# Kernel optimization log

Measured on AMD Instinct MI355X. Metric: run time of the kernel, lower is better.

## Reference

```python
import math
import jax, jax.numpy as jnp
from jax import lax
import numpy as np

D_MODEL = 2048
BATCH = 32
SEQ = 256
DEPTH = 4
DEC_BATCH = 8
DEC_SEQ = 2048
PAST_LEN = 512

GRID_W = 64
WIN_R = 8
WIN_C = 16
Q_BLOCK = 128
EPS = 1e-6
ROPE_BASE = 10000.0
N_EVEN = (DEPTH + 1) // 2
N_ODD = DEPTH // 2
NA_DIM = 128
NA_WIDTH = D_MODEL // 2
NA_HEADS = NA_WIDTH // NA_DIM
MLA_NOPE = 128
MLA_ROPE = 64
MLA_V = 128
MLA_WIDTH = D_MODEL // 2
MLA_HEADS = MLA_WIDTH // MLA_V
MLA_Q_LORA = D_MODEL // 4
MLA_KV_LORA = D_MODEL // 8
EVEN_SPLITS = (NA_WIDTH, NA_WIDTH, NA_WIDTH, NA_WIDTH, MLA_Q_LORA, MLA_KV_LORA, MLA_ROPE, MLA_WIDTH)
EVEN_IN = 4 * NA_WIDTH + MLA_Q_LORA + MLA_KV_LORA + MLA_ROPE + MLA_WIDTH
DIFF_HEADS = 8
DIFF_D = D_MODEL // (2 * DIFF_HEADS)
DIFF_WIDTH = 2 * DIFF_HEADS * DIFF_D
ODD_IN = 4 * DIFF_WIDTH
NA_SCALE = NA_DIM ** -0.5
MLA_SCALE = (MLA_NOPE + MLA_ROPE) ** -0.5
DIFF_SCALE = DIFF_D ** -0.5


def _split(x, sizes):
    out, start = [], 0
    for s in sizes:
        out.append(x[..., start:start + s])
        start += s
    return out


def rmsnorm(x, g):
    x32 = x.astype(jnp.float32)
    y = x32 * lax.rsqrt(jnp.mean(x32 * x32, axis=-1, keepdims=True) + EPS)
    return (y * g.astype(jnp.float32)).astype(x.dtype)


def modulation(cond, w_ada, b_ada):
    ada = (jax.nn.silu(cond) @ w_ada + b_ada)[:, None, :]
    return jnp.split(ada, 3, axis=-1)


def rope_1d(x, pos):
    half = x.shape[-1] // 2
    inv = ROPE_BASE ** (-jnp.arange(half, dtype=jnp.float32) / half)
    ang = pos.astype(jnp.float32)[:, None] * inv[None, :]
    cos = jnp.cos(ang)[:, None, :]
    sin = jnp.sin(ang)[:, None, :]
    x1 = x[..., :half].astype(jnp.float32)
    x2 = x[..., half:].astype(jnp.float32)
    return jnp.concatenate([x1 * cos - x2 * sin, x2 * cos + x1 * sin], axis=-1).astype(x.dtype)


def axial_rope(x, rows, cols):
    a = x.shape[-1] // 2
    return jnp.concatenate([rope_1d(x[..., :a], rows), rope_1d(x[..., a:], cols)], axis=-1)


def dense_attention(q, k, v, scale):
    B, Sq, H, d = q.shape
    nb = Sq // Q_BLOCK
    qb = q.reshape(B, nb, Q_BLOCK, H, d).transpose(1, 0, 2, 3, 4)

    def block(q_blk):
        s = jnp.einsum('bqhd,bkhd->bhqk', q_blk, k).astype(jnp.float32) * scale
        p = jax.nn.softmax(s, axis=-1).astype(v.dtype)
        return jnp.einsum('bhqk,bkhd->bqhd', p, v)

    o = lax.map(block, qb)
    return o.transpose(1, 0, 2, 3, 4).reshape(B, Sq, H, v.shape[-1])


def na_tables(rows):
    wr = min(WIN_R, rows)
    r = np.arange(rows)
    c = np.arange(GRID_W)
    rs = np.clip(r - wr // 2, 0, rows - wr)
    cs = np.clip(c - WIN_C // 2, 0, GRID_W - WIN_C)
    kr = rs[:, None] + np.arange(wr)[None, :]
    kc = cs[:, None] + np.arange(WIN_C)[None, :]
    key_idx = kr[:, None, :, None] * GRID_W + kc[None, :, None, :]
    dr = kr - r[:, None]
    dc = kc - c[:, None]
    bias_idx = (dr[:, None, :, None] + WIN_R - 1) * (2 * WIN_C - 1) + (dc[None, :, None, :] + WIN_C - 1)
    K = wr * WIN_C
    return (jnp.asarray(key_idx.reshape(rows, GRID_W, K), dtype=jnp.int32),
            jnp.asarray(bias_idx.reshape(rows, GRID_W, K), dtype=jnp.int32))


def na_latent(q, k, v, k_ctx, v_ctx, rpb):
    B, S, H, d = q.shape
    rows = S // GRID_W
    key_idx, bias_idx = na_tables(rows)
    rpb_flat = rpb.reshape(H, -1)
    qr = q.reshape(B, rows, GRID_W, H, d).transpose(1, 0, 2, 3, 4)

    def row_block(args):
        q_blk, kidx, bidx = args
        k_win = k[:, kidx]
        v_win = v[:, kidx]
        bias = rpb_flat[:, bidx].astype(jnp.float32)
        s_win = jnp.einsum('bqhd,bqkhd->bhqk', q_blk, k_win).astype(jnp.float32) * NA_SCALE + bias[None]
        s_ctx = jnp.einsum('bqhd,bkhd->bhqk', q_blk, k_ctx).astype(jnp.float32) * NA_SCALE
        p = jax.nn.softmax(jnp.concatenate([s_win, s_ctx], axis=-1), axis=-1).astype(v.dtype)
        K = kidx.shape[-1]
        return (jnp.einsum('bhqk,bqkhd->bqhd', p[..., :K], v_win)
                + jnp.einsum('bhqk,bkhd->bqhd', p[..., K:], v_ctx))

    o = lax.map(row_block, (qr, key_idx, bias_idx))
    return o.transpose(1, 0, 2, 3, 4).reshape(B, S, H, d)


def even_project(h, w_in, g_q, w_uq, g_kv):
    B, S, _ = h.shape
    qa, ka, va, ga, cq, ckv_raw, kpe, gb = _split(h @ w_in, EVEN_SPLITS)
    heads = lambda t: t.reshape(B, S, NA_HEADS, NA_DIM)
    q_mla = (rmsnorm(cq, g_q) @ w_uq).reshape(B, S, MLA_HEADS, MLA_NOPE + MLA_ROPE)
    ckv = rmsnorm(ckv_raw, g_kv)
    return heads(qa), heads(ka), heads(va), ga, q_mla, ckv, kpe, gb


def mla_kv(ckv, kpe, w_ukv):
    B, S, _ = ckv.shape
    kv = (ckv @ w_ukv).reshape(B, S, MLA_HEADS, MLA_NOPE + MLA_V)
    k = jnp.concatenate([kv[..., :MLA_NOPE],
                         jnp.broadcast_to(kpe[:, :, None, :], (B, S, MLA_HEADS, MLA_ROPE))], axis=-1)
    return k, kv[..., MLA_NOPE:]


def even_merge(oa, ga, ob, gb, w_out):
    B, S = ga.shape[:2]
    y = jnp.concatenate([oa.reshape(B, S, -1) * jax.nn.silu(ga),
                         ob.reshape(B, S, -1) * jax.nn.silu(gb)], axis=-1)
    return y @ w_out


def even_context(h, w_in, w_out, g_q, w_uq, g_kv, w_ukv):
    qa, ka, va, ga, q_mla, ckv, kpe, gb = even_project(h, w_in, g_q, w_uq, g_kv)
    oa = dense_attention(qa, ka, va, NA_SCALE)
    kb, vb = mla_kv(ckv, kpe, w_ukv)
    ob = dense_attention(q_mla, kb, vb, MLA_SCALE)
    return even_merge(oa, ga, ob, gb, w_out), (ka, va, ckv, kpe)


def even_latent(h, ctx_k, ctx_v, ctx_ckv, ctx_kpe, rows, cols, w_in, w_out, rpb, g_q, w_uq, g_kv, w_ukv):
    qa, ka, va, ga, q_mla, ckv, kpe, gb = even_project(h, w_in, g_q, w_uq, g_kv)
    oa = na_latent(qa, ka, va, ctx_k, ctx_v, rpb)
    q_mla = jnp.concatenate([q_mla[..., :MLA_NOPE], axial_rope(q_mla[..., MLA_NOPE:], rows, cols)], axis=-1)
    kpe = axial_rope(kpe[:, :, None, :], rows, cols)[:, :, 0, :]
    kb_lat, vb_lat = mla_kv(ckv, kpe, w_ukv)
    kb_ctx, vb_ctx = mla_kv(ctx_ckv, ctx_kpe, w_ukv)
    ob = dense_attention(q_mla, jnp.concatenate([kb_ctx, kb_lat], axis=1),
                         jnp.concatenate([vb_ctx, vb_lat], axis=1), MLA_SCALE)
    return even_merge(oa, ga, ob, gb, w_out)


def odd_project(h, w_in):
    B, S, _ = h.shape
    q, k, v, g = jnp.split(h @ w_in, 4, axis=-1)
    q = q.reshape(B, S, DIFF_HEADS, 2, DIFF_D)
    k = k.reshape(B, S, DIFF_HEADS, 2, DIFF_D)
    v = v.reshape(B, S, DIFF_HEADS, 2 * DIFF_D)
    return q, k, v, g


def diff_rope(t, rows, cols):
    B, S = t.shape[:2]
    return axial_rope(t.reshape(B, S, 2 * DIFF_HEADS, DIFF_D), rows, cols).reshape(B, S, DIFF_HEADS, 2, DIFF_D)


def diff_attend(q, k, v, g, lam_params, g_sub, lam_init, w_out):
    B, S = q.shape[:2]
    o1 = dense_attention(q[..., 0, :], k[..., 0, :], v, DIFF_SCALE)
    o2 = dense_attention(q[..., 1, :], k[..., 1, :], v, DIFF_SCALE)
    lp = lam_params.astype(jnp.float32)
    lam = jnp.exp(jnp.sum(lp[0] * lp[1])) - jnp.exp(jnp.sum(lp[2] * lp[3])) + lam_init
    o = rmsnorm(o1 - lam.astype(o1.dtype) * o2, g_sub) * (1.0 - lam_init)
    return (o.reshape(B, S, -1) * jax.nn.silu(g)) @ w_out


def odd_context(h, w_in, w_out, lam_params, g_sub, lam_init):
    B, S, _ = h.shape
    q, k, v, g = odd_project(h, w_in)
    y = diff_attend(q, k, v, g, lam_params, g_sub, lam_init, w_out)
    return y, (k.reshape(B, S, DIFF_HEADS, 2 * DIFF_D), v)


def odd_latent(h, ctx_k, ctx_v, rows, cols, w_in, w_out, lam_params, g_sub, lam_init):
    B, L = ctx_k.shape[:2]
    q, k, v, g = odd_project(h, w_in)
    q = diff_rope(q, rows, cols)
    k = diff_rope(k, rows, cols)
    k_all = jnp.concatenate([ctx_k.reshape(B, L, DIFF_HEADS, 2, DIFF_D), k], axis=1)
    v_all = jnp.concatenate([ctx_v, v], axis=1)
    return diff_attend(q, k_all, v_all, g, lam_params, g_sub, lam_init, w_out)


def setup_inputs(seed: int = 0) -> dict:
    key = jax.random.key(seed)
    ks = jax.random.split(key, 32)
    nrm = lambda k, shape, s: jax.random.normal(k, shape, jnp.float32) * s
    D = D_MODEL
    return {
        'x_prompt': nrm(ks[0], (BATCH, SEQ, D), 1.0),
        'x_sample': nrm(ks[1], (DEC_BATCH, DEC_SEQ, D), 1.0),
        'cache_na_k': nrm(ks[2], (DEC_BATCH, N_EVEN, PAST_LEN, NA_HEADS, NA_DIM), 1.0),
        'cache_na_v': nrm(ks[3], (DEC_BATCH, N_EVEN, PAST_LEN, NA_HEADS, NA_DIM), 1.0),
        'cache_mla_ckv': nrm(ks[4], (DEC_BATCH, N_EVEN, PAST_LEN, MLA_KV_LORA), 1.0),
        'cache_mla_kpe': nrm(ks[5], (DEC_BATCH, N_EVEN, PAST_LEN, MLA_ROPE), 1.0),
        'cache_diff_k': nrm(ks[6], (DEC_BATCH, N_ODD, PAST_LEN, DIFF_HEADS, 2 * DIFF_D), 1.0),
        'cache_diff_v': nrm(ks[7], (DEC_BATCH, N_ODD, PAST_LEN, DIFF_HEADS, 2 * DIFF_D), 1.0),
        'c': nrm(ks[8], (DEC_BATCH, D), 1.0),
        'c_ctx': nrm(ks[9], (D,), 1.0),
        'w_ada': nrm(ks[10], (DEPTH, D, 3 * D), 0.5 * D ** -0.5),
        'b_ada': nrm(ks[11], (DEPTH, 3 * D), 0.01),
        'g_pre': 1.0 + nrm(ks[12], (DEPTH, D), 0.01),
        'g_post': 1.0 + nrm(ks[13], (DEPTH, D), 0.01),
        'w_in_even': nrm(ks[14], (N_EVEN, D, EVEN_IN), D ** -0.5),
        'w_out_even': nrm(ks[15], (N_EVEN, NA_WIDTH + MLA_WIDTH, D), (NA_WIDTH + MLA_WIDTH) ** -0.5),
        'na_rpb': nrm(ks[16], (N_EVEN, NA_HEADS, 2 * WIN_R - 1, 2 * WIN_C - 1), 0.1),
        'mla_g_q': 1.0 + nrm(ks[17], (N_EVEN, MLA_Q_LORA), 0.01),
        'mla_w_uq': nrm(ks[18], (N_EVEN, MLA_Q_LORA, MLA_HEADS * (MLA_NOPE + MLA_ROPE)), MLA_Q_LORA ** -0.5),
        'mla_g_kv': 1.0 + nrm(ks[19], (N_EVEN, MLA_KV_LORA), 0.01),
        'mla_w_ukv': nrm(ks[20], (N_EVEN, MLA_KV_LORA, MLA_HEADS * (MLA_NOPE + MLA_V)), MLA_KV_LORA ** -0.5),
        'w_in_odd': nrm(ks[21], (N_ODD, D, ODD_IN), D ** -0.5),
        'w_out_odd': nrm(ks[22], (N_ODD, DIFF_WIDTH, D), DIFF_WIDTH ** -0.5),
        'diff_lambda': nrm(ks[23], (N_ODD, 4, DIFF_D), 0.1),
        'diff_g': 1.0 + nrm(ks[24], (N_ODD, 2 * DIFF_D), 0.01),
    }


def reference(x_prompt, x_sample, cache_na_k, cache_na_v, cache_mla_ckv, cache_mla_kpe, cache_diff_k,
              cache_diff_v, c, c_ctx, w_ada, b_ada, g_pre, g_post, w_in_even, w_out_even, na_rpb,
# ... rest of the reference not shown
```

## Files before the change

kernel.hip:

```cpp
#include <hip/hip_runtime.h>
#include <hip/hip_cooperative_groups.h>
#include <cstdio>
#include <cstdint>
namespace cg = cooperative_groups;

#define DI __device__ __forceinline__
typedef unsigned short bfu;
using bf16x8 = __attribute__((ext_vector_type(8))) short;
using s16x4  = __attribute__((ext_vector_type(4))) short;
using f32x16 = __attribute__((ext_vector_type(16))) float;
using f32x4  = __attribute__((ext_vector_type(4))) float;
using u32x4  = __attribute__((ext_vector_type(4))) unsigned;
using u32x2  = __attribute__((ext_vector_type(2))) unsigned;
typedef __bf16 bf2_t __attribute__((ext_vector_type(2)));
typedef float f2_t __attribute__((ext_vector_type(2)));

constexpr int D = 2048, TP = 8192, TS = 16384, T = 24576, TALL = 28672;
constexpr int EVEN_IN = 5952, ODD_IN = 8192;
constexpr float EPS = 1e-6f;
constexpr float LOG2E = 1.4426950408889634f;
constexpr float LOG2_ROPE = 13.287712379549449f;

constexpr size_t OUT_YP = 0, OUT_YS = 16777216, OUT_NAK = 50331648, OUT_NAV = 67108864, OUT_CKV = 83886080,
                 OUT_KPE = 88080384, OUT_DK = 89128960, OUT_DV = 122683392;
// ... 324 lines not shown
#undef LDB
#undef MMA
#undef WAIT_V
#undef WAIT_L
#undef BAR
#undef SCHED

  const int jr = (wc & 1) * 16 + fr;
  if constexpr (EPI == EPI_O1) {
    if (brow >= TP && bcol < 4096) {
      const float inv = exp2f(-(float)jr * (LOG2_ROPE / 32.f));
      const bool colrope = (wc >> 1) & 1;
#pragma unroll
      for (int ai = 0; ai < 2; ++ai)
#pragma unroll
        for (int m = 0; m < 4; ++m)
#pragma unroll
          for (int j = 0; j < 4; ++j) {
            int row = brow + ai * 128 + wr * 64 + m * 16 + fq * 4 + j;
            int s = (row - TP) & 2047;
            float ang = (float)(colrope ? (s & 63) : (s >> 6)) * inv;
            float cs = __cosf(ang), sn = __sinf(ang);
#pragma unroll
            for (int bj = 0; bj < 2; ++bj) {
              float x1 = acc[ai][bj][m][0][j], x2 = acc[ai][bj][m][1][j];
              acc[ai][bj][m][0][j] = x1 * cs - x2 * sn;
              acc[ai][bj][m][1][j] = x2 * cs + x1 * sn;
            }
          }
    }
  }
#pragma unroll
  for (int ai = 0; ai < 2; ++ai)
#pragma unroll
    for (int bj = 0; bj < 2; ++bj)
#pragma unroll
      for (int n = 0; n < 2; ++n) {
        const int colg = bcol + bj * 128 + (wc >> 1) * 64 + n * 32 + (wc & 1) * 16;
        const int col = colg + fr;
#pragma unroll
        for (int m = 0; m < 4; ++m)
#pragma unroll
          for (int j = 0; j < 4; ++j) {
            const int row = brow + ai * 128 + wr * 64 + m * 16 + fq * 4 + j;
            const float v = acc[ai][bj][m][n][j];
            if constexpr (EPI == EPI_E1) {
              if (colg < EVEN_IN) {
                ((bfu*)(p.ws + WS_PBUF))[(size_t)row * EVEN_IN + col] = f2bf(v);
                if (brow < TP) {
                  size_t orow = (size_t)((row >> 8) * 2 + li) * 256 + (row & 255);
                  if (colg >= 1024 && colg < 2048) p.out[OUT_NAK + orow * 1024 + (col - 1024)] = v;
                  else if (colg >= 2048 && colg < 3072) p.out[OUT_NAV + orow * 1024 + (col - 2048)] = v;
                  else if (colg >= 4864 && colg < 4928) p.out[OUT_KPE + orow * 64 + (col - 4864)] = v;
                }
              }
            } else if constexpr (EPI == EPI_O1) {
              ((bfu*)(p.ws + WS_PBUF))[(size_t)row * ODD_IN + col] = f2bf(v);
              if (brow < TP) {
                size_t orow = (size_t)((row >> 8) * 2 + li) * 256 + (row & 255);
                if (colg >= 2048 && colg < 4096) p.out[OUT_DK + orow * 2048 + (col - 2048)] = v;
                else if (colg >= 4096 && colg < 6144) p.out[OUT_DV + orow * 2048 + (col - 4096)] = v;
              }
            } else if constexpr (EPI == EPI_QM) {
              ((bfu*)(p.ws + WS_QM))[(size_t)row * 1536 + col] = f2bf(v);
            } else if constexpr (EPI == EPI_KV) {
              int hd = col >> 8, jj = col & 255;
              if (jj < 128) ((bfu*)(p.ws + WS_KMLA))[(size_t)row * 1536 + hd * 192 + jj] = f2bf(v);
              else ((bfu*)(p.ws + WS_VMLA))[(size_t)row * 1024 + hd * 128 + (jj - 128)] = f2bf(v);
            } else {
              ((float*)(p.ws + WS_YBUF))[(size_t)row * D + col] = v;
            }
          }
      }
}

DI int tile_id(int it) {
  const int G = gridDim.x;
  const int pb = (G & 7) == 0 ? (blockIdx.x & 7) * (G >> 3) + (blockIdx.x >> 3) : blockIdx.x;
  return it * G + pb;
}
DI void tile_mn(int id, int nN, int& m, int& n) {
  int grp = id / (8 * nN), rem = id % (8 * nN);
  m = grp * 8 + (rem & 7); n = rem >> 3;
}

DI void phase_mid(const Params& p, int li) {
  const int tid = opaque(threadIdx.x), lane = tid & 63, wid = tid >> 6;
  const bfu* P = (const bfu*)(p.ws + WS_PBUF);
  bfu* cqn = (bfu*)(p.ws + WS_CQN);
  bfu* ckvn = (bfu*)(p.ws + WS_CKVN);
  bfu* kmla = (bfu*)(p.ws + WS_KMLA);
  const float* gq = p.in[17] + li * 512;
  const float* gkv = p.in[19] + li * 256;
  for (int t = blockIdx.x * 8 + wid; t < TALL; t += gridDim.x * 8) {
    float kp;
    if (t < T) {
      const bfu* Pr = P + (size_t)t * EVEN_IN;
      {
        u32x4 w = *(const u32x4*)(Pr + 4096 + lane * 8);
        float v[8] = {bflo(w[0]), bfhi(w[0]), bflo(w[1]), bfhi(w[1]), bflo(w[2]), bfhi(w[2]), bflo(w[3]), bfhi(w[3])};
        float ss = 0;
#pragma unroll
        for (int e = 0; e < 8; ++e) ss += v[e] * v[e];
        ss = wave_sum(ss);
        float rstd = rsqrtf(ss * (1.f / 512.f) + EPS);
#pragma unroll
        for (int e = 0; e < 8; ++e) v[e] = v[e] * rstd * gq[lane * 8 + e];
        u32x4 o = {cvtpk(v[0], v[1]), cvtpk(v[2], v[3]), cvtpk(v[4], v[5]), cvtpk(v[6], v[7])};
        *(u32x4*)(cqn + (size_t)t * 512 + lane * 8) = o;
      }
      {
        u32x2 w = *(const u32x2*)(Pr + 4608 + lane * 4);
        float v[4] = {bflo(w[0]), bfhi(w[0]), bflo(w[1]), bfhi(w[1])};
        float ss = v[0] * v[0] + v[1] * v[1] + v[2] * v[2] + v[3] * v[3];
        ss = wave_sum(ss);
        float rstd = rsqrtf(ss * (1.f / 256.f) + EPS);
#pragma unroll
        for (int e = 0; e < 4; ++e) v[e] = v[e] * rstd * gkv[lane * 4 + e];
        u32x2 o = {cvtpk(v[0], v[1]), cvtpk(v[2], v[3])};
        *(u32x2*)(ckvn + (size_t)t * 256 + lane * 4) = o;
        if (t < TP) {
          size_t orow = (size_t)((t >> 8) * 2 + li) * 256 + (t & 255);
          f32x4 f = {v[0], v[1], v[2], v[3]};
          *(f32x4*)(p.out + OUT_CKV + orow * 256 + lane * 4) = f;
        }
      }
      kp = bf2f(Pr[4864 + lane]);
      if (t >= TP) {
        int s = (t - TP) & 2047;
        float pos = (float)(lane < 32 ? (s >> 6) : (s & 63));
        int jj = lane & 15;
        float inv = exp2f(-(float)jj * (LOG2_ROPE / 16.f));
        float ang = pos * inv;
        float cs = __cosf(ang), sn = __sinf(ang);
        float pv = __shfl_xor(kp, 16);
        kp = (lane & 16) ? (kp * cs + pv * sn) : (kp * cs - pv * sn);
      }
    } else {
      int ci = t - T;
      int b = ci >> 9, j = ci & 511;
      size_t crow_ = (size_t)(b * 2 + li) * 512 + j;
      f32x4 f = *(const f32x4*)(p.in[4] + crow_ * 256 + lane * 4);
      u32x2 o = {cvtpk(f[0], f[1]), cvtpk(f[2], f[3])};
      *(u32x2*)(ckvn + (size_t)t * 256 + lane * 4) = o;
      kp = p.in[5][crow_ * 64 + lane];
    }
    bfu kb = f2bf(kp);
#pragma unroll
    for (int hd = 0; hd < 8; ++hd) kmla[(size_t)t * 1536 + hd * 192 + 128 + lane] = kb;
  }
}

struct Seg { const bfu* K; const bfu* V; int ldk, ldv, n; };
constexpr int ATT_V_OFF = 25600, ATT_BIAS_OFF = 25600 + 20480;
constexpr int ATT_TR_ROW = 132;
constexpr int ATT_HALF_LDS = 4 * 32 * ATT_TR_ROW * 4;

template <int DQK, bool NA, bool ROPEQ>
DI void attn_core(const int tid, f32x16* o, const bfu* __restrict__ Qrow, const Seg& s0, const Seg& s1, float C, char* lds,
                  int gr, int gc, int kr0, float prow, float pcol) {
  constexpr int KROW = DQK * 2 + 16, VROW = 320;
  constexpr int ND = DQK / 16;
  const int lane = tid & 63, r32 = lane & 31, hh = lane >> 5;
  char* Ksm = lds; char* Vsm = lds + ATT_V_OFF;
  const float* sbias = (const float*)(lds + ATT_BIAS_OFF);
  bf16x8 qr[ND];
#pragma unroll
  for (int d0 = 0; d0 < ND; ++d0) qr[d0] = *(const bf16x8*)(Qrow + d0 * 16);
  if constexpr (ROPEQ) {
#pragma unroll
    for (int pr = 0; pr < 2; ++pr) {
      float pos = pr == 0 ? prow : pcol;
      bf16x8 a = qr[8 + 2 * pr], b = qr[9 + 2 * pr];
      float xa[8], xb[8];
#pragma unroll
      for (int e = 0; e < 8; ++e) {
        float inv = exp2f(-(float)(8 * hh + e) * (LOG2_ROPE / 16.f));
        float ang = pos * inv;
        float cs = __cosf(ang), sn = __sinf(ang);
        float x1 = bf2f((bfu)a[e]), x2 = bf2f((bfu)b[e]);
        xa[e] = x1 * cs - x2 * sn; xb[e] = x2 * cs + x1 * sn;
      }
      u32x4 wa = {cvtpk(xa[0], xa[1]), cvtpk(xa[2], xa[3]), cvtpk(xa[4], xa[5]), cvtpk(xa[6], xa[7])};
      u32x4 wb = {cvtpk(xb[0], xb[1]), cvtpk(xb[2], xb[3]), cvtpk(xb[4], xb[5]), cvtpk(xb[6], xb[7])};
      qr[8 + 2 * pr] = __builtin_bit_cast(bf16x8, wa); qr[9 + 2 * pr] = __builtin_bit_cast(bf16x8, wb);
    }
  }
#pragma unroll
  for (int d = 0; d < 4; ++d)
#pragma unroll
    for (int r = 0; r < 16; ++r) o[d][r] = 0.f;
  float m = -1e30f, l = 0.f;
  const int nt0 = s0.n >> 6, ntile = nt0 + (s1.n >> 6);
  const int rs = min(max(gr - 4, 0), 24), cs_ = min(max(gc - 8, 0), 48);
  const int vbase = ((hh * 4 + ((lane & 15) >> 2)) * VROW) + (16 * ((lane >> 4) & 1) + 4 * (lane & 3)) * 2;
  for (int j = 0; j < ntile; ++j) {
    const bool in0 = j < nt0;
    const bfu* Kp = in0 ? s0.K + (size_t)(j * 64) * s0.ldk : s1.K + (size_t)((j - nt0) * 64) * s1.ldk;
    const bfu* Vp = in0 ? s0.V + (size_t)(j * 64) * s0.ldv : s1.V + (size_t)((j - nt0) * 64) * s1.ldv;
    const int ldk = in0 ? s0.ldk : s1.ldk, ldv = in0 ? s0.ldv : s1.ldv;
    __syncthreads();
    __builtin_amdgcn_sched_barrier(0);
#pragma unroll
    for (int hb = 0; hb < DQK / 64; ++hb) {
      bf16x8 kv[2];
#pragma unroll
      for (int i = 0; i < 2; ++i) {
        int c = tid + 256 * (hb * 2 + i), key = c / (DQK / 8), cc = c % (DQK / 8);
        kv[i] = *(const bf16x8*)(Kp + (size_t)key * ldk + cc * 8);
      }
#pragma unroll
      for (int i = 0; i < 2; ++i) {
        int c = tid + 256 * (hb * 2 + i), key = c / (DQK / 8), cc = c % (DQK / 8);
        *(bf16x8*)(Ksm + key * KROW + cc * 16) = kv[i];
      }
      __builtin_amdgcn_sched_barrier(0);
    }
#pragma unroll
    for (int hb = 0; hb < 2; ++hb) {
      bf16x8 vv[2];
#pragma unroll
      for (int i = 0; i < 2; ++i) {
        int c = tid + 256 * (hb * 2 + i), key = c >> 4, cc = c & 15;
        vv[i] = *(const bf16x8*)(Vp + (size_t)key * ldv + cc * 8);
      }
#pragma unroll
      for (int i = 0; i < 2; ++i) {
        int c = tid + 256 * (hb * 2 + i), key = c >> 4, cc = c & 15;
        *(bf16x8*)(Vsm + key * VROW + cc * 16) = vv[i];
      }
      __builtin_amdgcn_sched_barrier(0);
    }
    __syncthreads();
    f32x16 p0, p1;
#pragma unroll
    for (int r = 0; r < 16; ++r) { p0[r] = 0.f; p1[r] = 0.f; }
#pragma unroll
    for (int d0 = 0; d0 < ND; ++d0) {
      bf16x8 k0 = *(const bf16x8*)(Ksm + r32 * KROW + d0 * 32 + hh * 16);
      bf16x8 k1 = *(const bf16x8*)(Ksm + (32 + r32) * KROW + d0 * 32 + hh * 16);
      p0 = mfma(k0, qr[d0], p0);
      p1 = mfma(k1, qr[d0], p1);
    }
    if (NA && !in0) {
      const int kr = kr0 + (j - nt0);
      const bool rowok = (kr >= rs) && (kr < rs + 8);
      const int brow = (kr - gr + 7) * 31 - gc + 15;
#pragma unroll
      for (int r = 0; r < 16; ++r) {
        int kc0 = crow(r, hh), kc1 = 32 + kc0;
        bool ok0 = rowok && (kc0 >= cs_) && (kc0 < cs_ + 16);
        bool ok1 = rowok && (kc1 >= cs_) && (kc1 < cs_ + 16);
        float b0 = sbias[ok0 ? brow + kc0 : 0], b1 = sbias[ok1 ? brow + kc1 : 0];
        p0[r] = ok0 ? p0[r] * C + b0 : -1e30f;
        p1[r] = ok1 ? p1[r] * C + b1 : -1e30f;
      }
    } else {
#pragma unroll
      for (int r = 0; r < 16; ++r) { p0[r] *= C; p1[r] *= C; }
    }
    float mx = p0[0];
#pragma unroll
    for (int r = 1; r < 16; ++r) mx = fmaxf(mx, p0[r]);
#pragma unroll
    for (int r = 0; r < 16; ++r) mx = fmaxf(mx, p1[r]);
    mx = fmaxf(mx, __shfl_xor(mx, 32));
    const float mn = fmaxf(m, mx);
    const float alpha = __builtin_amdgcn_exp2f(m - mn);
    m = mn;
    float ps = 0.f;
#pragma unroll
    for (int r = 0; r < 16; ++r) { p0[r] = __builtin_amdgcn_exp2f(p0[r] - mn); ps += p0[r]; }
#pragma unroll
    for (int r = 0; r < 16; ++r) { p1[r] = __builtin_amdgcn_exp2f(p1[r] - mn); ps += p1[r]; }
    ps += __shfl_xor(ps, 32);
    l = l * alpha + ps;
#pragma unroll
    for (int d = 0; d < 4; ++d)
#pragma unroll
      for (int r = 0; r < 16; ++r) o[d][r] *= alpha;
    bf16x8 pa[4];
    {
      u32x4 w0 = {cvtpk(p0[0], p0[1]), cvtpk(p0[2], p0[3]), cvtpk(p0[4], p0[5]), cvtpk(p0[6], p0[7])};
      u32x4 w1 = {cvtpk(p0[8], p0[9]), cvtpk(p0[10], p0[11]), cvtpk(p0[12], p0[13]), cvtpk(p0[14], p0[15])};
      u32x4 w2 = {cvtpk(p1[0], p1[1]), cvtpk(p1[2], p1[3]), cvtpk(p1[4], p1[5]), cvtpk(p1[6], p1[7])};
      u32x4 w3 = {cvtpk(p1[8], p1[9]), cvtpk(p1[10], p1[11]), cvtpk(p1[12], p1[13]), cvtpk(p1[14], p1[15])};
      pa[0] = __builtin_bit_cast(bf16x8, w0); pa[1] = __builtin_bit_cast(bf16x8, w1);
      pa[2] = __builtin_bit_cast(bf16x8, w2); pa[3] = __builtin_bit_cast(bf16x8, w3);
    }
#pragma unroll
    for (int d = 0; d < 4; ++d) {
#pragma unroll
      for (int s = 0; s < 4; ++s) {
        const int offlo = (16 * s) * VROW + d * 64, offhi = (16 * s + 8) * VROW + d * 64;
        s16x4 lo = __builtin_amdgcn_ds_read_tr16_b64_v4i16((s16x4 __attribute__((address_space(3)))*)(Vsm + vbase + offlo));
        s16x4 hi = __builtin_amdgcn_ds_read_tr16_b64_v4i16((s16x4 __attribute__((address_space(3)))*)(Vsm + vbase + offhi));
        bf16x8 vb = {lo[0], lo[1], lo[2], lo[3], hi[0], hi[1], hi[2], hi[3]};
        o[d] = mfma(vb, pa[s], o[d]);
      }
    }
  }
  const float linv = 1.f / l;
#pragma unroll
  for (int d = 0; d < 4; ++d)
#pragma unroll
    for (int r = 0; r < 16; ++r) o[d][r] *= linv;
}

DI float* tr_stage(const int tid, const f32x16* o, char* lds) {
  const int lane = tid & 63, wid = tid >> 6, r32 = lane & 31, hh = lane >> 5;
  float* tr = (float*)lds + wid * (32 * ATT_TR_ROW);
  __syncthreads();
#pragma unroll
  for (int d = 0; d < 4; ++d)
#pragma unroll
    for (int g = 0; g < 4; ++g) {
      f32x4 v = {o[d][4 * g], o[d][4 * g + 1], o[d][4 * g + 2], o[d][4 * g + 3]};
      *(f32x4*)(tr + r32 * ATT_TR_ROW + d * 32 + 8 * g + 4 * hh) = v;
    }
  return tr;
}

DI void store_gated(const int tid, const Params& p, const f32x16* o, int t0, int gcol, int ocol, char* lds) {
  const int lane = tid & 63, wid = tid >> 6;
  const bfu* P = (const bfu*)(p.ws + WS_PBUF);
  bfu* O = (bfu*)(p.ws + WS_HBUF);
  const float* tr = tr_stage(tid, o, lds);
  for (int rr = 0; rr < 32; ++rr) {
    size_t t = (size_t)(t0 + wid * 32 + rr);
    f2_t v = *(const f2_t*)(tr + rr * ATT_TR_ROW + lane * 2);
    unsigned g = *(const unsigned*)(P + t * EVEN_IN + gcol + lane * 2);
    *(unsigned*)(O + t * D + ocol + lane * 2) = cvtpk(v[0] * silu(bflo(g)), v[1] * silu(bfhi(g)));
  }
}


DI void phase_attn_even(const Params& p, int li, char* lds0) {
  const bfu* P = (const bfu*)(p.ws + WS_PBUF);
  const bfu* Qm = (const bfu*)(p.ws + WS_QM);
  const bfu* Km = (const bfu*)(p.ws + WS_KMLA);
  const bfu* Vm = (const bfu*)(p.ws + WS_VMLA);
  const bfu* cnk = (const bfu*)(p.ws + WS_C_NAK);
  const bfu* cnv = (const bfu*)(p.ws + WS_C_NAV);
  const float CM = 0.07216878364870322f * LOG2E;
  const float CN = 0.08838834764831845f * LOG2E;
  int pair = blockIdx.x;
  for (; pair < 512; pair += gridDim.x) {
    const int tf = opaque(threadIdx.x), half = tf >> 8, tid = tf & 255, lane = tid & 63, wid = tid >> 6, r32 = lane & 31, hh = lane >> 5;
    char* lds = lds0 + half * ATT_HALF_LDS;
    const int item = pair * 2 + half;
    f32x16 o[4];
    int b = item >> 7, hd = (item >> 4) & 7, qb = item & 15;
    int t0 = TP + b * 2048 + qb * 128;
    int trow = t0 + wid * 32 + r32;
    int s = qb * 128 + wid * 32 + r32;
    Seg s0 = {Km + (size_t)(T + b * 512) * 1536 + hd * 192, Vm + (size_t)(T + b * 512) * 1024 + hd * 128, 1536, 1024, 512};
    Seg s1 = {Km + (size_t)(TP + b * 2048) * 1536 + hd * 192, Vm + (size_t)(TP + b * 2048) * 1024 + hd * 128, 1536, 1024, 2048};
    attn_core<192, false, true>(tid, o, Qm + (size_t)trow * 1536 + hd * 192 + hh * 8, s0, s1, CM, lds, 0, 0, 0, (float)(s >> 6), (float)(s & 63));
    store_gated(tid, p, o, t0, 4928 + hd * 128, 1024 + hd * 128, lds);
  }
  for (; pair < 1024; pair += gridDim.x) {
    const int tf = opaque(threadIdx.x), half = tf >> 8, tid = tf & 255, lane = tid & 63, wid = tid >> 6, r32 = lane & 31, hh = lane >> 5;
    char* lds = lds0 + half * ATT_HALF_LDS;
    const int it = (pair - 512) * 2 + half;
    f32x16 o[4];
    int b = it >> 7, qb = (it >> 3) & 15, hd = it & 7;
    int t0 = TP + b * 2048 + qb * 128;
    int trow = t0 + wid * 32 + r32;
    int qi = wid * 32 + r32;
    int gr = qb * 2 + (qi >> 6), gc = qi & 63;
    int kr0 = min(max(qb * 2 - 4, 0), 24);
    int kr1 = min(max(qb * 2 + 1 - 4, 0), 24) + 8;
    __syncthreads();
    float* sb = (float*)(lds + ATT_BIAS_OFF);
    for (int idx = tid; idx < 465; idx += 256) sb[idx] = p.in[16][(size_t)(li * 8 + hd) * 465 + idx] * LOG2E;
    Seg s0 = {cnk + (size_t)((b * 2 + li) * 512) * 1024 + hd * 128, cnv + (size_t)((b * 2 + li) * 512) * 1024 + hd * 128, 1024, 1024, 512};
    const bfu* Pl = P + (size_t)(TP + b * 2048 + kr0 * 64) * EVEN_IN;
    Seg s1 = {Pl + 1024 + hd * 128, Pl + 2048 + hd * 128, EVEN_IN, EVEN_IN, (kr1 - kr0) * 64};
    attn_core<128, true, false>(tid, o, P + (size_t)trow * EVEN_IN + hd * 128 + hh * 8, s0, s1, CN, lds, gr, gc, kr0, 0.f, 0.f);
    store_gated(tid, p, o, t0, 3072 + hd * 128, hd * 128, lds);
  }
  for (; pair < 1280; pair += gridDim.x) {
    const int tf = opaque(threadIdx.x), half = tf >> 8, tid = tf & 255, lane = tid & 63, wid = tid >> 6, r32 = lane & 31, hh = lane >> 5;
    char* lds = lds0 + half * ATT_HALF_LDS;
    const int it = (pair - 1024) * 2 + half;
    f32x16 o[4];
    int b = it >> 4, hd = (it >> 1) & 7, qb = it & 1;
    int t0 = b * 256 + qb * 128;
    int trow = t0 + wid * 32 + r32;
    Seg s0 = {Km + (size_t)(b * 256) * 1536 + hd * 192, Vm + (size_t)(b * 256) * 1024 + hd * 128, 1536, 1024, 256};
    Seg s1 = {s0.K, s0.V, 1536, 1024, 0};
    attn_core<192, false, false>(tid, o, Qm + (size_t)trow * 1536 + hd * 192 + hh * 8, s0, s1, CM, lds, 0, 0, 0, 0.f, 0.f);
    store_gated(tid, p, o, t0, 4928 + hd * 128, 1024 + hd * 128, lds);
  }
  for (; pair < 1536; pair += gridDim.x) {
    const int tf = opaque(threadIdx.x), half = tf >> 8, tid = tf & 255, lane = tid & 63, wid = tid >> 6, r32 = lane & 31, hh = lane >> 5;
    char* lds = lds0 + half * ATT_HALF_LDS;
    const int it = (pair - 1280) * 2 + half;
    f32x16 o[4];
    int b = it >> 4, hd = (it >> 1) & 7, qb = it & 1;
    int t0 = b * 256 + qb * 128;
    int trow = t0 + wid * 32 + r32;
    const bfu* Pb = P + (size_t)(b * 256) * EVEN_IN;
    Seg s0 = {Pb + 1024 + hd * 128, Pb + 2048 + hd * 128, EVEN_IN, EVEN_IN, 256};
    Seg s1 = {s0.K, s0.V, EVEN_IN, EVEN_IN, 0};
    attn_core<128, false, false>(tid, o, P + (size_t)trow * EVEN_IN + hd * 128 + hh * 8, s0, s1, CN, lds, 0, 0, 0, 0.f, 0.f);
    store_gated(tid, p, o, t0, 3072 + hd * 128, hd * 128, lds);
  }
}

DI void phase_attn_odd(const Params& p, int l, char* lds0) {
  const int li = l >> 1;
  const bfu* P = (const bfu*)(p.ws + WS_PBUF);
  bfu* O = (bfu*)(p.ws + WS_HBUF);
  const bfu* cdk = (const bfu*)(p.ws + WS_C_DK);
  const bfu* cdv = (const bfu*)(p.ws + WS_C_DV);
  const float CD = 0.08838834764831845f * LOG2E;
  const float lam_init = 0.8f - 0.6f * expf(-0.3f * (float)l);
  float lam;
  {
    const float* lp = p.in[23] + li * 512;
    float s1 = 0.f, s2 = 0.f;
    for (int k = 0; k < 128; ++k) { s1 += lp[k] * lp[128 + k]; s2 += lp[256 + k] * lp[384 + k]; }
    lam = expf(s1) - expf(s2) + lam_init;
  }
  const float* gsub = p.in[24] + li * 256;
  for (int pair = blockIdx.x; pair < 768; pair += gridDim.x) {
    const int tf = opaque(threadIdx.x), half_ = tf >> 8, tid = tf & 255, lane = tid & 63, wid = tid >> 6, r32 = lane & 31, hh = lane >> 5;
    char* lds = lds0 + half_ * ATT_HALF_LDS;
    const int item = pair * 2 + half_;
    float* scr = (float*)(p.ws + WS_SCR) + (size_t)(blockIdx.x * 2 + half_) * 32768;
    int b, hd, qb, t0; Seg s0, s1;
    if (item < 1024) {
      b = item >> 7; hd = (item >> 4) & 7; qb = item & 15;
      t0 = TP + b * 2048 + qb * 128;
      const bfu* Pl = P + (size_t)(TP + b * 2048) * ODD_IN;
      s0 = Seg{cdk + (size_t)((b * 2 + li) * 512) * 2048 + hd * 256, cdv + (size_t)((b * 2 + li) * 512) * 2048 + hd * 256, 2048, 2048, 512};
      s1 = Seg{Pl + 2048 + hd * 256, Pl + 4096 + hd * 256, ODD_IN, ODD_IN, 2048};
    } else {
      int it = item - 1024;
      b = it >> 4; hd = (it >> 1) & 7; qb = it & 1;
      t0 = b * 256 + qb * 128;
      const bfu* Pb = P + (size_t)(b * 256) * ODD_IN;
      s0 = Seg{Pb + 2048 + hd * 256, Pb + 4096 + hd * 256, ODD_IN, ODD_IN, 256};
      s1 = Seg{s0.K, s0.V, ODD_IN, ODD_IN, 0};
    }
    const int trow = t0 + wid * 32 + r32;
    float ssq = 0.f;
    for (int pass = 0; pass < 4; ++pass) {
      const int vh = pass >> 1, c = pass & 1;
      f32x16 o[4];
      Seg a0 = s0, a1 = s1;
      a0.K += c * 128; a1.K += c * 128; a0.V += vh * 128; a1.V += vh * 128;
      attn_core<128, false, false>(tid, o, P + (size_t)trow * ODD_IN + hd * 256 + c * 128 + hh * 8, a0, a1, CD, lds, 0, 0, 0, 0.f, 0.f);
      float* sc = scr + vh * 16384 + tid;
      if (c == 1) {
        float ss = 0.f;
#pragma unroll
        for (int d = 0; d < 4; ++d)
#pragma unroll
          for (int r = 0; r < 16; ++r) {
            float dd = sc[(d * 16 + r) * 256] - lam * o[d][r];
            o[d][r] = dd; ss += dd * dd;
          }
        ssq += ss;
      }
#pragma unroll
      for (int d = 0; d < 4; ++d)
#pragma unroll
        for (int r = 0; r < 16; ++r) sc[(d * 16 + r) * 256] = o[d][r];
    }
    ssq += __shfl_xor(ssq, 32);
    const float rstd = rsqrtf(ssq * (1.f / 256.f) + EPS) * (1.f - lam_init);
    for (int half = 0; half < 2; ++half) {
      f32x16 o[4];
      const float* sc = scr + half * 16384 + tid;
#pragma unroll
      for (int d = 0; d < 4; ++d)
#pragma unroll
        for (int r = 0; r < 16; ++r) o[d][r] = sc[(d * 16 + r) * 256] * rstd;
      const float* tr = tr_stage(tid, o, lds);
      const int colb = hd * 256 + half * 128 + lane * 2;
      const float g0 = gsub[half * 128 + lane * 2], g1 = gsub[half * 128 + lane * 2 + 1];
      for (int rr = 0; rr < 32; ++rr) {
        size_t t = (size_t)(t0 + wid * 32 + rr);
        f2_t v = *(const f2_t*)(tr + rr * ATT_TR_ROW + lane * 2);
        unsigned g = *(const unsigned*)(P + t * ODD_IN + 6144 + colb);
        *(unsigned*)(O + t * D + colb) = cvtpk(v[0] * g0 * silu(bflo(g)), v[1] * g1 * silu(bfhi(g)));
      }
    }
  }
}

#ifndef PM
#define PM 0xffff
#endif
template <int EPI>
DI void gemm_phase(const Params& p, const bfu* A, const bfu* Bt, int K, int nM, int nN, int li, char* lds) {
  const int ntiles = nM * nN;
  for (int it = 0; it * (int)gridDim.x < ntiles; ++it) {
    int id = tile_id(it);
    if (id >= ntiles) continue;
    int m, n; tile_mn(id, nN, m, n);
    gemm256<EPI>(p, A, Bt, K, m * 256, n * 256, li, lds);
  }
}

DI void run_phase(const Params& p, int ph, char* lds) {
  if (ph == 0) { if (PM & 1) phase_prep(p, lds); return; }
  if (ph == 1) { if (PM & 2) phase_rows(p, 0, 0, lds); return; }
  const int q = ph - 2, pair = q / 10, r = q % 10;
  const bfu* hbuf = (const bfu*)(p.ws + WS_HBUF);
  if (r < 6) {
    const int l = 2 * pair, li = pair;
    if (r == 0 && (PM & 4)) {
      gemm_phase<EPI_E1>(p, hbuf, (const bfu*)(p.ws + WS_WT_IN_E) + (size_t)li * EVEN_PAD * D, D, 96, 24, li, lds);
    } else if (r == 1 && (PM & 8)) {
      phase_mid(p, li);
    } else if (r == 2 && (PM & 16)) {
      gemm_phase<EPI_QM>(p, (const bfu*)(p.ws + WS_CQN), (const bfu*)(p.ws + WS_WT_UQ) + (size_t)li * 1536 * 512, 512, 96, 6, li, lds);
      gemm_phase<EPI_KV>(p, (const bfu*)(p.ws + WS_CKVN), (const bfu*)(p.ws + WS_WT_UKV) + (size_t)li * 2048 * 256, 256, 112, 8, li, lds);
    } else if (r == 3 && (PM & 32)) {
      phase_attn_even(p, li, lds);
    } else if (r == 4 && (PM & 64)) {
      gemm_phase<EPI_Y>(p, hbuf, (const bfu*)(p.ws + WS_WT_OUT_E) + (size_t)li * D * D, D, 96, 8, li, lds);
    } else if (r == 5 && (PM & 128)) {
      phase_rows(p, 1, l, lds);
    }
  } else {
    const int l = 2 * pair + 1, li = pair, k = r - 6;
    if (k == 0 && (PM & 256)) {
      gemm_phase<EPI_O1>(p, hbuf, (const bfu*)(p.ws + WS_WT_IN_O) + (size_t)li * ODD_IN * D, D, 96, 32, li, lds);
    } else if (k == 1 && (PM & 512)) {
      phase_attn_odd(p, l, lds);
    } else if (k == 2 && (PM & 1024)) {
      gemm_phase<EPI_Y>(p, hbuf, (const bfu*)(p.ws + WS_WT_OUT_O) + (size_t)li * D * D, D, 96, 8, li, lds);
    } else if (k == 3 && (PM & 2048)) {
      phase_rows(p, 1, l, lds);
    }
  }
}

constexpr int N_PHASES = 22;
constexpr int LDS_BYTES = 2 * ATT_HALF_LDS;

__global__ void __launch_bounds__(512, 2) fwd_megakernel(Params p) {
  __shared__ __attribute__((aligned(16))) char lds[LDS_BYTES];
  cg::grid_group grid = cg::this_grid();
  for (int ph = p.lo; ph < p.hi; ++ph) {
    run_phase(p, ph, lds);
    if (ph + 1 < p.hi) grid.sync();
  }
}

extern "C" void kernel_launch(void* const* d_in, const int* in_sizes, int n_in, void* d_out, int out_size, void* d_ws, size_t ws_size,
                              hipStream_t stream) {
  static int grid_blocks = 0;
  if (!grid_blocks) {
    int dev = 0, cus = 0, per_cu = 0;
    (void)hipGetDevice(&dev);
    (void)hipDeviceGetAttribute(&cus, hipDeviceAttributeMultiprocessorCount, dev);
    (void)hipOccupancyMaxActiveBlocksPerMultiprocessor(&per_cu, fwd_megakernel, 512, 0);
    if (per_cu < 1) per_cu = 1;
    per_cu = 1;
    grid_blocks = cus * per_cu;
    if (grid_blocks > 512) grid_blocks = 512;
  }
  if (n_in != 25 || ws_size < WS_NEED) {
    fprintf(stderr, "kernel_launch: bad n_in %d or ws_size %zu < %zu\n", n_in, ws_size, (size_t)WS_NEED);
    return;
  }
  Params p{};
  for (int i = 0; i < 25; ++i) p.in[i] = (const float*)d_in[i];
  p.out = (float*)d_out;
  p.ws = (char*)d_ws;
  p.lo = 0; p.hi = N_PHASES;
  void* args[] = {&p};
  hipError_t e = hipLaunchCooperativeKernel((void*)fwd_megakernel, dim3(grid_blocks), dim3(512), args, 0, stream);
  if (e != hipSuccess) fprintf(stderr, "cooperative launch failed: %s (grid %d)\n", hipGetErrorString(e), grid_blocks);
}
```

Baseline: 9.849 ms.

## Double-buffer attention K/V tiles via direct global-to-LDS loads with swizzle, 256-row items

Attention tile loads now use global_load_lds (direct DMA into LDS) into two alternating buffers, so the next K/V tile is prefetched while the current one is computed, replacing the register-staged loads and padded rows with an XOR-swizzled layout. Work items are reorganised so the whole 512-thread block handles 256 query rows per item instead of splitting the block into two independent 256-thread halves, and the odd-layer scratch layout follows. The rescale of the output accumulator is skipped when the running max does not change. This gives up some item-level parallelism and changes LDS footprint and scheduling in exchange for overlapping memory traffic with compute.

Measured after the change: 8.808 ms. 10.6% less time.

```diff
diff --git a/kernel.hip b/kernel.hip
--- a/kernel.hip
+++ b/kernel.hip
@@ -500,18 +500,37 @@
 }
 
 struct Seg { const bfu* K; const bfu* V; int ldk, ldv, n; };
-constexpr int ATT_V_OFF = 25600, ATT_BIAS_OFF = 25600 + 20480;
+constexpr int ATT_KB = 24576, ATT_VB = 16384, ATT_BUF = ATT_KB + ATT_VB;
+constexpr int ATT_BIAS_OFF = 2 * ATT_BUF;
 constexpr int ATT_TR_ROW = 132;
-constexpr int ATT_HALF_LDS = 4 * 32 * ATT_TR_ROW * 4;
+
+template <int DQK>
+DI void attn_issue(const int tid, const bfu* __restrict__ Kp, const bfu* __restrict__ Vp, int ldk, int ldv, char* buf) {
+  constexpr int KROWB = DQK * 2;
+#pragma unroll
+  for (int i = 0; i < DQK / 64; ++i) {
+    int bb = i * 8192 + tid * 16, row = bb / KROWB, cpos = (bb % KROWB) >> 4, c = cpos ^ (row & 7);
+    __builtin_amdgcn_global_load_lds((const unsigned*)(Kp + (size_t)row * ldk + c * 8),
+                                     (__attribute__((address_space(3))) unsigned*)(buf + bb), 16, 0, 0);
+  }
+#pragma unroll
+  for (int i = 0; i < 2; ++i) {
+    int bb = i * 8192 + tid * 16, row = bb >> 8, cpos = (bb & 255) >> 4, c = cpos ^ ((row & 3) << 2);
+    __builtin_amdgcn_global_load_lds((const unsigned*)(Vp + (size_t)row * ldv + c * 8),
+                                     (__attribute__((address_space(3))) unsigned*)(buf + ATT_KB + bb), 16, 0, 0);
+  }
+}
 
 template <int DQK, bool NA, bool ROPEQ>
 DI void attn_core(const int tid, f32x16* o, const bfu* __restrict__ Qrow, const Seg& s0, const Seg& s1, float C, char* lds,
                   int gr, int gc, int kr0, float prow, float pcol) {
-  constexpr int KROW = DQK * 2 + 16, VROW = 320;
+  constexpr int KROWB = DQK * 2;
   constexpr int ND = DQK / 16;
   const int lane = tid & 63, r32 = lane & 31, hh = lane >> 5;
-  char* Ksm = lds; char* Vsm = lds + ATT_V_OFF;
   const float* sbias = (const float*)(lds + ATT_BIAS_OFF);
+  const int nt0 = s0.n >> 6, ntile = nt0 + (s1.n >> 6);
+  __syncthreads();
+  attn_issue<DQK>(tid, s0.K, s0.V, s0.ldk, s0.ldv, lds);
   bf16x8 qr[ND];
 #pragma unroll
   for (int d0 = 0; d0 < ND; ++d0) qr[d0] = *(const bf16x8*)(Qrow + d0 * 16);
@@ -539,58 +558,36 @@
 #pragma unroll
     for (int r = 0; r < 16; ++r) o[d][r] = 0.f;
   float m = -1e30f, l = 0.f;
-  const int nt0 = s0.n >> 6, ntile = nt0 + (s1.n >> 6);
   const int rs = min(max(gr - 4, 0), 24), cs_ = min(max(gc - 8, 0), 48);
-  const int vbase = ((hh * 4 + ((lane & 15) >> 2)) * VROW) + (16 * ((lane >> 4) & 1) + 4 * (lane & 3)) * 2;
+  int kad[4];
+#pragma unroll
+  for (int q = 0; q < 4; ++q) kad[q] = r32 * KROWB + (((q * 2 + hh) ^ (r32 & 7)) << 4);
+  const int q_ = (lane & 15) >> 2;
+  int vad[4];
+#pragma unroll
+  for (int d = 0; d < 4; ++d) vad[d] = ATT_KB + (hh * 4 + q_) * 256 + ((d ^ q_) << 6) + (16 * ((lane >> 4) & 1) + 4 * (lane & 3)) * 2;
   for (int j = 0; j < ntile; ++j) {
-    const bool in0 = j < nt0;
-    const bfu* Kp = in0 ? s0.K + (size_t)(j * 64) * s0.ldk : s1.K + (size_t)((j - nt0) * 64) * s1.ldk;
-    const bfu* Vp = in0 ? s0.V + (size_t)(j * 64) * s0.ldv : s1.V + (size_t)((j - nt0) * 64) * s1.ldv;
-    const int ldk = in0 ? s0.ldk : s1.ldk, ldv = in0 ? s0.ldv : s1.ldv;
-    __syncthreads();
-    __builtin_amdgcn_sched_barrier(0);
-#pragma unroll
-    for (int hb = 0; hb < DQK / 64; ++hb) {
-      bf16x8 kv[2];
-#pragma unroll
-      for (int i = 0; i < 2; ++i) {
-        int c = tid + 256 * (hb * 2 + i), key = c / (DQK / 8), cc = c % (DQK / 8);
-        kv[i] = *(const bf16x8*)(Kp + (size_t)key * ldk + cc * 8);
-      }
-#pragma unroll
-      for (int i = 0; i < 2; ++i) {
-        int c = tid + 256 * (hb * 2 + i), key = c / (DQK / 8), cc = c % (DQK / 8);
-        *(bf16x8*)(Ksm + key * KROW + cc * 16) = kv[i];
-      }
-      __builtin_amdgcn_sched_barrier(0);
-    }
-#pragma unroll
-    for (int hb = 0; hb < 2; ++hb) {
-      bf16x8 vv[2];
-#pragma unroll
-      for (int i = 0; i < 2; ++i) {
-        int c = tid + 256 * (hb * 2 + i), key = c >> 4, cc = c & 15;
-        vv[i] = *(const bf16x8*)(Vp + (size_t)key * ldv + cc * 8);
-      }
-#pragma unroll
-      for (int i = 0; i < 2; ++i) {
-        int c = tid + 256 * (hb * 2 + i), key = c >> 4, cc = c & 15;
-        *(bf16x8*)(Vsm + key * VROW + cc * 16) = vv[i];
-      }
-      __builtin_amdgcn_sched_barrier(0);
-    }
-    __syncthreads();
+    asm volatile("s_waitcnt vmcnt(0)" ::: "memory");
+    __builtin_amdgcn_s_barrier();
+    if (j + 1 < ntile) {
+      const int jn = j + 1;
+      const bool in0 = jn < nt0;
+      const bfu* Kp = in0 ? s0.K + (size_t)(jn * 64) * s0.ldk : s1.K + (size_t)((jn - nt0) * 64) * s1.ldk;
+      const bfu* Vp = in0 ? s0.V + (size_t)(jn * 64) * s0.ldv : s1.V + (size_t)((jn - nt0) * 64) * s1.ldv;
+      attn_issue<DQK>(tid, Kp, Vp, in0 ? s0.ldk : s1.ldk, in0 ? s0.ldv : s1.ldv, lds + (jn & 1) * ATT_BUF);
+    }
+    const char* buf = lds + (j & 1) * ATT_BUF;
     f32x16 p0, p1;
 #pragma unroll
     for (int r = 0; r < 16; ++r) { p0[r] = 0.f; p1[r] = 0.f; }
 #pragma unroll
     for (int d0 = 0; d0 < ND; ++d0) {
-      bf16x8 k0 = *(const bf16x8*)(Ksm + r32 * KROW + d0 * 32 + hh * 16);
-      bf16x8 k1 = *(const bf16x8*)(Ksm + (32 + r32) * KROW + d0 * 32 + hh * 16);
+      bf16x8 k0 = *(const bf16x8*)(buf + kad[d0 & 3] + (d0 >> 2) * 128);
+      bf16x8 k1 = *(const bf16x8*)(buf + kad[d0 & 3] + (d0 >> 2) * 128 + 32 * KROWB);
       p0 = mfma(k0, qr[d0], p0);
       p1 = mfma(k1, qr[d0], p1);
     }
-    if (NA && !in0) {
+    if (NA && j >= nt0) {
       const int kr = kr0 + (j - nt0);
       const bool rowok = (kr >= rs) && (kr < rs + 8);
       const int brow = (kr - gr + 7) * 31 - gc + 15;
@@ -623,10 +620,12 @@
     for (int r = 0; r < 16; ++r) { p1[r] = __builtin_amdgcn_exp2f(p1[r] - mn); ps += p1[r]; }
     ps += __shfl_xor(ps, 32);
     l = l * alpha + ps;
-#pragma unroll
-    for (int d = 0; d < 4; ++d)
-#pragma unroll
-      for (int r = 0; r < 16; ++r) o[d][r] *= alpha;
+    if (__any(alpha != 1.f)) {
+#pragma unroll
+      for (int d = 0; d < 4; ++d)
+#pragma unroll
+        for (int r = 0; r < 16; ++r) o[d][r] *= alpha;
+    }
     bf16x8 pa[4];
     {
       u32x4 w0 = {cvtpk(p0[0], p0[1]), cvtpk(p0[2], p0[3]), cvtpk(p0[4], p0[5]), cvtpk(p0[6], p0[7])};
@@ -640,9 +639,8 @@
     for (int d = 0; d < 4; ++d) {
 #pragma unroll
       for (int s = 0; s < 4; ++s) {
-        const int offlo = (16 * s) * VROW + d * 64, offhi = (16 * s + 8) * VROW + d * 64;
-        s16x4 lo = __builtin_amdgcn_ds_read_tr16_b64_v4i16((s16x4 __attribute__((address_space(3)))*)(Vsm + vbase + offlo));
-        s16x4 hi = __builtin_amdgcn_ds_read_tr16_b64_v4i16((s16x4 __attribute__((address_space(3)))*)(Vsm + vbase + offhi));
+        s16x4 lo = __builtin_amdgcn_ds_read_tr16_b64_v4i16((s16x4 __attribute__((address_space(3)))*)(buf + vad[d] + (16 * s) * 256));
+        s16x4 hi = __builtin_amdgcn_ds_read_tr16_b64_v4i16((s16x4 __attribute__((address_space(3)))*)(buf + vad[d] + (16 * s + 8) * 256));
         bf16x8 vb = {lo[0], lo[1], lo[2], lo[3], hi[0], hi[1], hi[2], hi[3]};
         o[d] = mfma(vb, pa[s], o[d]);
       }
@@ -682,8 +680,7 @@
   }
 }
 
-
-DI void phase_attn_even(const Params& p, int li, char* lds0) {
+DI void phase_attn_even(const Params& p, int li, char* lds) {
   const bfu* P = (const bfu*)(p.ws + WS_PBUF);
   const bfu* Qm = (const bfu*)(p.ws + WS_QM);
   const bfu* Km = (const bfu*)(p.ws + WS_KMLA);
@@ -692,62 +689,57 @@
   const bfu* cnv = (const bfu*)(p.ws + WS_C_NAV);
   const float CM = 0.07216878364870322f * LOG2E;
   const float CN = 0.08838834764831845f * LOG2E;
-  int pair = blockIdx.x;
-  for (; pair < 512; pair += gridDim.x) {
-    const int tf = opaque(threadIdx.x), half = tf >> 8, tid = tf & 255, lane = tid & 63, wid = tid >> 6, r32 = lane & 31, hh = lane >> 5;
-    char* lds = lds0 + half * ATT_HALF_LDS;
-    const int item = pair * 2 + half;
+  int item = blockIdx.x;
+  for (; item < 512; item += gridDim.x) {
+    const int tid = opaque(threadIdx.x), lane = tid & 63, wid = tid >> 6, r32 = lane & 31, hh = lane >> 5;
     f32x16 o[4];
-    int b = item >> 7, hd = (item >> 4) & 7, qb = item & 15;
-    int t0 = TP + b * 2048 + qb * 128;
+    int b = item >> 6, hd = (item >> 3) & 7, qb = item & 7;
+    int t0 = TP + b * 2048 + qb * 256;
     int trow = t0 + wid * 32 + r32;
-    int s = qb * 128 + wid * 32 + r32;
+    int s = qb * 256 + wid * 32 + r32;
     Seg s0 = {Km + (size_t)(T + b * 512) * 1536 + hd * 192, Vm + (size_t)(T + b * 512) * 1024 + hd * 128, 1536, 1024, 512};
     Seg s1 = {Km + (size_t)(TP + b * 2048) * 1536 + hd * 192, Vm + (size_t)(TP + b * 2048) * 1024 + hd * 128, 1536, 1024, 2048};
     attn_core<192, false, true>(tid, o, Qm + (size_t)trow * 1536 + hd * 192 + hh * 8, s0, s1, CM, lds, 0, 0, 0, (float)(s >> 6), (float)(s & 63));
     store_gated(tid, p, o, t0, 4928 + hd * 128, 1024 + hd * 128, lds);
   }
-  for (; pair < 1024; pair += gridDim.x) {
-    const int tf = opaque(threadIdx.x), half = tf >> 8, tid = tf & 255, lane = tid & 63, wid = tid >> 6, r32 = lane & 31, hh = lane >> 5;
-    char* lds = lds0 + half * ATT_HALF_LDS;
-    const int it = (pair - 512) * 2 + half;
+  for (; item < 1024; item += gridDim.x) {
+    const int tid = opaque(threadIdx.x), lane = tid & 63, wid = tid >> 6, r32 = lane & 31, hh = lane >> 5;
+    const int it = item - 512;
     f32x16 o[4];
-    int b = it >> 7, qb = (it >> 3) & 15, hd = it & 7;
-    int t0 = TP + b * 2048 + qb * 128;
+    int b = it >> 6, hd = (it >> 3) & 7, qb = it & 7;
+    int t0 = TP + b * 2048 + qb * 256;
     int trow = t0 + wid * 32 + r32;
     int qi = wid * 32 + r32;
-    int gr = qb * 2 + (qi >> 6), gc = qi & 63;
-    int kr0 = min(max(qb * 2 - 4, 0), 24);
-    int kr1 = min(max(qb * 2 + 1 - 4, 0), 24) + 8;
+    int gr = qb * 4 + (qi >> 6), gc = qi & 63;
+    int kr0 = min(max(qb * 4 - 4, 0), 24);
+    int kr1 = min(max(qb * 4 + 3 - 4, 0), 24) + 8;
     __syncthreads();
     float* sb = (float*)(lds + ATT_BIAS_OFF);
-    for (int idx = tid; idx < 465; idx += 256) sb[idx] = p.in[16][(size_t)(li * 8 + hd) * 465 + idx] * LOG2E;
+    for (int idx = tid; idx < 465; idx += 512) sb[idx] = p.in[16][(size_t)(li * 8 + hd) * 465 + idx] * LOG2E;
     Seg s0 = {cnk + (size_t)((b * 2 + li) * 512) * 1024 + hd * 128, cnv + (size_t)((b * 2 + li) * 512) * 1024 + hd * 128, 1024, 1024, 512};
     const bfu* Pl = P + (size_t)(TP + b * 2048 + kr0 * 64) * EVEN_IN;
     Seg s1 = {Pl + 1024 + hd * 128, Pl + 2048 + hd * 128, EVEN_IN, EVEN_IN, (kr1 - kr0) * 64};
     attn_core<128, true, false>(tid, o, P + (size_t)trow * EVEN_IN + hd * 128 + hh * 8, s0, s1, CN, lds, gr, gc, kr0, 0.f, 0.f);
     store_gated(tid, p, o, t0, 3072 + hd * 128, hd * 128, lds);
   }
-  for (; pair < 1280; pair += gridDim.x) {
-    const int tf = opaque(threadIdx.x), half = tf >> 8, tid = tf & 255, lane = tid & 63, wid = tid >> 6, r32 = lane & 31, hh = lane >> 5;
-    char* lds = lds0 + half * ATT_HALF_LDS;
-    const int it = (pair - 1024) * 2 + half;
+  for (; item < 1280; item += gridDim.x) {
+    const int tid = opaque(threadIdx.x), lane = tid & 63, wid = tid >> 6, r32 = lane & 31, hh = lane >> 5;
+    const int it = item - 1024;
     f32x16 o[4];
-    int b = it >> 4, hd = (it >> 1) & 7, qb = it & 1;
-    int t0 = b * 256 + qb * 128;
+    int b = it >> 3, hd = it & 7;
+    int t0 = b * 256;
     int trow = t0 + wid * 32 + r32;
     Seg s0 = {Km + (size_t)(b * 256) * 1536 + hd * 192, Vm + (size_t)(b * 256) * 1024 + hd * 128, 1536, 1024, 256};
     Seg s1 = {s0.K, s0.V, 1536, 1024, 0};
     attn_core<192, false, false>(tid, o, Qm + (size_t)trow * 1536 + hd * 192 + hh * 8, s0, s1, CM, lds, 0, 0, 0, 0.f, 0.f);
     store_gated(tid, p, o, t0, 4928 + hd * 128, 1024 + hd * 128, lds);
   }
-  for (; pair < 1536; pair += gridDim.x) {
-    const int tf = opaque(threadIdx.x), half = tf >> 8, tid = tf & 255, lane = tid & 63, wid = tid >> 6, r32 = lane & 31, hh = lane >> 5;
-    char* lds = lds0 + half * ATT_HALF_LDS;
-    const int it = (pair - 1280) * 2 + half;
+  for (; item < 1536; item += gridDim.x) {
+    const int tid = opaque(threadIdx.x), lane = tid & 63, wid = tid >> 6, r32 = lane & 31, hh = lane >> 5;
+    const int it = item - 1280;
     f32x16 o[4];
-    int b = it >> 4, hd = (it >> 1) & 7, qb = it & 1;
-    int t0 = b * 256 + qb * 128;
+    int b = it >> 3, hd = it & 7;
+    int t0 = b * 256;
     int trow = t0 + wid * 32 + r32;
     const bfu* Pb = P + (size_t)(b * 256) * EVEN_IN;
     Seg s0 = {Pb + 1024 + hd * 128, Pb + 2048 + hd * 128, EVEN_IN, EVEN_IN, 256};
@@ -757,12 +749,13 @@
   }
 }
 
-DI void phase_attn_odd(const Params& p, int l, char* lds0) {
+DI void phase_attn_odd(const Params& p, int l, char* lds) {
   const int li = l >> 1;
   const bfu* P = (const bfu*)(p.ws + WS_PBUF);
   bfu* O = (bfu*)(p.ws + WS_HBUF);
   const bfu* cdk = (const bfu*)(p.ws + WS_C_DK);
   const bfu* cdv = (const bfu*)(p.ws + WS_C_DV);
+  float* scr = (float*)(p.ws + WS_SCR) + (size_t)blockIdx.x * 65536;
   const float CD = 0.08838834764831845f * LOG2E;
   const float lam_init = 0.8f - 0.6f * expf(-0.3f * (float)l);
   float lam;
@@ -773,22 +766,19 @@
     lam = expf(s1) - expf(s2) + lam_init;
   }
   const float* gsub = p.in[24] + li * 256;
-  for (int pair = blockIdx.x; pair < 768; pair += gridDim.x) {
-    const int tf = opaque(threadIdx.x), half_ = tf >> 8, tid = tf & 255, lane = tid & 63, wid = tid >> 6, r32 = lane & 31, hh = lane >> 5;
-    char* lds = lds0 + half_ * ATT_HALF_LDS;
-    const int item = pair * 2 + half_;
-    float* scr = (float*)(p.ws + WS_SCR) + (size_t)(blockIdx.x * 2 + half_) * 32768;
-    int b, hd, qb, t0; Seg s0, s1;
-    if (item < 1024) {
-      b = item >> 7; hd = (item >> 4) & 7; qb = item & 15;
-      t0 = TP + b * 2048 + qb * 128;
+  for (int item = blockIdx.x; item < 768; item += gridDim.x) {
+    const int tid = opaque(threadIdx.x), lane = tid & 63, wid = tid >> 6, r32 = lane & 31, hh = lane >> 5;
+    int b, hd, t0; Seg s0, s1;
+    if (item < 512) {
+      b = item >> 6; hd = (item >> 3) & 7; int qb = item & 7;
+      t0 = TP + b * 2048 + qb * 256;
       const bfu* Pl = P + (size_t)(TP + b * 2048) * ODD_IN;
       s0 = Seg{cdk + (size_t)((b * 2 + li) * 512) * 2048 + hd * 256, cdv + (size_t)((b * 2 + li) * 512) * 2048 + hd * 256, 2048, 2048, 512};
       s1 = Seg{Pl + 2048 + hd * 256, Pl + 4096 + hd * 256, ODD_IN, ODD_IN, 2048};
     } else {
-      int it = item - 1024;
-      b = it >> 4; hd = (it >> 1) & 7; qb = it & 1;
-      t0 = b * 256 + qb * 128;
+      int it = item - 512;
+      b = it >> 3; hd = it & 7;
+      t0 = b * 256;
       const bfu* Pb = P + (size_t)(b * 256) * ODD_IN;
       s0 = Seg{Pb + 2048 + hd * 256, Pb + 4096 + hd * 256, ODD_IN, ODD_IN, 256};
       s1 = Seg{s0.K, s0.V, ODD_IN, ODD_IN, 0};
@@ -801,14 +791,14 @@
       Seg a0 = s0, a1 = s1;
       a0.K += c * 128; a1.K += c * 128; a0.V += vh * 128; a1.V += vh * 128;
       attn_core<128, false, false>(tid, o, P + (size_t)trow * ODD_IN + hd * 256 + c * 128 + hh * 8, a0, a1, CD, lds, 0, 0, 0, 0.f, 0.f);
-      float* sc = scr + vh * 16384 + tid;
+      float* sc = scr + vh * 32768 + tid;
       if (c == 1) {
         float ss = 0.f;
 #pragma unroll
         for (int d = 0; d < 4; ++d)
 #pragma unroll
           for (int r = 0; r < 16; ++r) {
-            float dd = sc[(d * 16 + r) * 256] - lam * o[d][r];
+            float dd = sc[(d * 16 + r) * 512] - lam * o[d][r];
             o[d][r] = dd; ss += dd * dd;
           }
         ssq += ss;
@@ -816,17 +806,17 @@
 #pragma unroll
       for (int d = 0; d < 4; ++d)
 #pragma unroll
-        for (int r = 0; r < 16; ++r) sc[(d * 16 + r) * 256] = o[d][r];
+        for (int r = 0; r < 16; ++r) sc[(d * 16 + r) * 512] = o[d][r];
     }
     ssq += __shfl_xor(ssq, 32);
     const float rstd = rsqrtf(ssq * (1.f / 256.f) + EPS) * (1.f - lam_init);
     for (int half = 0; half < 2; ++half) {
       f32x16 o[4];
-      const float* sc = scr + half * 16384 + tid;
+      const float* sc = scr + half * 32768 + tid;
 #pragma unroll
       for (int d = 0; d < 4; ++d)
 #pragma unroll
-        for (int r = 0; r < 16; ++r) o[d][r] = sc[(d * 16 + r) * 256] * rstd;
+        for (int r = 0; r < 16; ++r) o[d][r] = sc[(d * 16 + r) * 512] * rstd;
       const float* tr = tr_stage(tid, o, lds);
       const int colb = hd * 256 + half * 128 + lane * 2;
       const float g0 = gsub[half * 128 + lane * 2], g1 = gsub[half * 128 + lane * 2 + 1];
@@ -890,7 +880,7 @@
 }
 
 constexpr int N_PHASES = 22;
-constexpr int LDS_BYTES = 2 * ATT_HALF_LDS;
+constexpr int LDS_BYTES = 8 * 32 * ATT_TR_ROW * 4;
 
 __global__ void __launch_bounds__(512, 2) fwd_megakernel(Params p) {
   __shared__ __attribute__((aligned(16))) char lds[LDS_BYTES];
```
